# Kernel tuning notes

Hardware: AMD Instinct MI355X
Metric: run time of the kernel (lower is better)

The kernel has to match this reference:

```python
import math
import jax, jax.numpy as jnp
from jax import lax

D_MODEL = 1024
BATCH = 4
SEQ = 4096
DEPTH = 2

BRANCH_WIDTH = 512
N_BRANCH = 3
S5_GROUP = 16
S5_GROUPS = BRANCH_WIDTH // S5_GROUP
S5_STATE = 64
S5_DT_MIN = 1e-3
S5_DT_MAX = 1e-1
S5_EIG_MAX = -1e-4
HG_HEADS = 4
HG_DK = 128
HG_DV = BRANCH_WIDTH // HG_HEADS
HG_KEY_WIDTH = HG_HEADS * HG_DK
HG_CHUNK = 64
RG_BLOCKS = 8
RG_BLOCK = BRANCH_WIDTH // RG_BLOCKS
RG_C = 8.0
CONV_WIDTH = 4
D_FF = 2816
EPS = 1e-6
IN_SPLIT_SIZES = (BRANCH_WIDTH, HG_KEY_WIDTH, HG_KEY_WIDTH, BRANCH_WIDTH, BRANCH_WIDTH, BRANCH_WIDTH, BRANCH_WIDTH)
IN_TOTAL = BRANCH_WIDTH + 2 * HG_KEY_WIDTH + 2 * BRANCH_WIDTH + 2 * BRANCH_WIDTH + N_BRANCH * D_MODEL


def rms_norm(x, w):
    xf = x.astype(jnp.float32)
    y = xf * lax.rsqrt(jnp.mean(xf * xf, axis=-1, keepdims=True) + EPS)
    return (y * w.astype(jnp.float32)).astype(x.dtype)


def swiglu(h, w_gate, w_up, w_down):
    return (jax.nn.silu(h @ w_gate) * (h @ w_up)) @ w_down


def _complex_affine_combine(e1, e2):
    a1r, a1i, b1r, b1i = e1
    a2r, a2i, b2r, b2i = e2
    return (a2r * a1r - a2i * a1i,
            a2r * a1i + a2i * a1r,
            a2r * b1r - a2i * b1i + b2r,
            a2r * b1i + a2i * b1r + b2i)


def _real_affine_combine(e1, e2):
    a1, b1 = e1
    a2, b2 = e2
    return (a2 * a1, a2 * b1 + b2)


def s5_mixer(u, lam_re, lam_im, log_dt, b_re, b_im, c_re, c_im, d_skip, glu_w, glu_b):
    f32 = jnp.float32
    bsz, seq, _ = u.shape
    uf = u.astype(f32)
    ug = uf.reshape(bsz, seq, S5_GROUPS, S5_GROUP)
    lr = jnp.minimum(lam_re.astype(f32), S5_EIG_MAX)
    li = lam_im.astype(f32)
    dt = jnp.exp(log_dt.astype(f32))[:, None]
    mag = jnp.exp(lr * dt)
    ar = mag * jnp.cos(li * dt)
    ai = mag * jnp.sin(li * dt)
    den = lr * lr + li * li
    fr = ((ar - 1.0) * lr + ai * li) / den
    fi = (ai * lr - (ar - 1.0) * li) / den
    br, bi = b_re.astype(f32), b_im.astype(f32)
    bbr = fr[..., None] * br - fi[..., None] * bi
    bbi = fr[..., None] * bi + fi[..., None] * br
    bu_r = jnp.einsum('blgc,gpc->blgp', ug, bbr)
    bu_i = jnp.einsum('blgc,gpc->blgp', ug, bbi)
    a_r = jnp.broadcast_to(ar, bu_r.shape)
    a_i = jnp.broadcast_to(ai, bu_i.shape)
    _, _, xr, xi = lax.associative_scan(_complex_affine_combine, (a_r, a_i, bu_r, bu_i), axis=1)
    y = (jnp.einsum('blgp,gcp->blgc', xr, c_re.astype(f32))
         - jnp.einsum('blgp,gcp->blgc', xi, c_im.astype(f32)))
    y = y.reshape(bsz, seq, BRANCH_WIDTH) + d_skip.astype(f32) * uf
    z = jax.nn.gelu(y)
    out = z * jax.nn.sigmoid(z @ glu_w.astype(f32) + glu_b.astype(f32))
    return out.astype(u.dtype)


def hgrn2_mixer(q, z_f, v, g, lb, norm_w):
    f32 = jnp.float32
    bsz, seq, _ = q.shape
    n_chunks = seq // HG_CHUNK
    lb = lb.astype(f32).reshape(HG_HEADS, HG_DK)
    qh = jax.nn.silu(q.astype(f32)).reshape(bsz, seq, HG_HEADS, HG_DK)
    zf = z_f.astype(f32).reshape(bsz, seq, HG_HEADS, HG_DK)
    log_f = jnp.log(lb + (1.0 - lb) * jax.nn.sigmoid(zf))
    kh = (1.0 - lb) * jax.nn.sigmoid(-zf)
    vh = v.astype(f32).reshape(bsz, seq, HG_HEADS, HG_DV)

    def to_chunks(t):
        return t.reshape(bsz, n_chunks, HG_CHUNK, HG_HEADS, t.shape[-1]).transpose(1, 0, 3, 2, 4)

    causal = jnp.tril(jnp.ones((HG_CHUNK, HG_CHUNK), dtype=bool))[:, :, None]

    def chunk_step(state, inp):
        qc, kc, vc, lfc = inp
        b = jnp.cumsum(lfc, axis=2)
        o_inter = jnp.einsum('bhcd,bhde->bhce', qc * jnp.exp(b), state)
        diff = b[:, :, :, None, :] - b[:, :, None, :, :]
        decay = jnp.where(causal, jnp.exp(jnp.where(causal, diff, 0.0)), 0.0)
        scores = jnp.einsum('bhtd,bhtsd,bhsd->bhts', qc, decay, kc)
        o_intra = jnp.einsum('bhts,bhse->bhte', scores, vc)
        b_last = b[:, :, -1:, :]
        new_state = (jnp.exp(b_last[:, :, 0, :])[..., None] * state
                     + jnp.einsum('bhsd,bhse->bhde', kc * jnp.exp(b_last - b), vc))
        return new_state, o_inter + o_intra

    s0 = jnp.zeros((bsz, HG_HEADS, HG_DK, HG_DV), f32)
    _, o = lax.scan(chunk_step, s0, (to_chunks(qh), to_chunks(kh), to_chunks(vh), to_chunks(log_f)))
    o = o.transpose(1, 0, 3, 2, 4).reshape(bsz, seq, HG_HEADS, HG_DV)
    o = o * lax.rsqrt(jnp.mean(o * o, axis=-1, keepdims=True) + EPS)
    o = o * norm_w.astype(f32).reshape(HG_HEADS, HG_DV)
    out = o.reshape(bsz, seq, BRANCH_WIDTH) * jax.nn.silu(g.astype(f32))
    return out.astype(q.dtype)


def rglru_mixer(xb, gate, conv_w, conv_b, wa, ba, wx, bx, lam):
    f32 = jnp.float32
    bsz, seq, _ = xb.shape
    xc = lax.conv_general_dilated(
        xb, conv_w[:, None, :], window_strides=(1,), padding=[(CONV_WIDTH - 1, 0)],
        dimension_numbers=('NWC', 'WIO', 'NWC'), feature_group_count=BRANCH_WIDTH) + conv_b
    xcf = xc.astype(f32)
    xblk = xcf.reshape(bsz, seq, RG_BLOCKS, RG_BLOCK)
    r = jax.nn.sigmoid(jnp.einsum('blhi,hij->blhj', xblk, wa.astype(f32)).reshape(bsz, seq, BRANCH_WIDTH) + ba.astype(f32))
    i = jax.nn.sigmoid(jnp.einsum('blhi,hij->blhj', xblk, wx.astype(f32)).reshape(bsz, seq, BRANCH_WIDTH) + bx.astype(f32))
    log_a = -RG_C * jax.nn.softplus(-lam.astype(f32)) * r
    a = jnp.exp(log_a)
    b = jnp.sqrt(-jnp.expm1(2.0 * log_a)) * (i * xcf)
    _, hseq = lax.associative_scan(_real_affine_combine, (a, b), axis=1)
    return (hseq * jax.nn.gelu(gate.astype(f32))).astype(xb.dtype)


def hybrid_mixer(h, w_in, branch_proj, w_out,
                 s5_lambda_re, s5_lambda_im, s5_log_dt, s5_b_re, s5_b_im, s5_c_re, s5_c_im,
                 s5_d, s5_glu_w, s5_glu_b, hg_lb, hg_norm_w,
                 rg_conv_w, rg_conv_b, rg_wa, rg_ba, rg_wx, rg_bx, rg_lambda):
    bsz, seq, _ = h.shape
    proj = h @ w_in
    points, acc = [], 0
    for s in IN_SPLIT_SIZES:
        acc += s
        points.append(acc)
    u_a, q_b, f_b, v_b, g_b, x_c, gate_c, gate_merge = jnp.split(proj, points, axis=-1)
    y_a = s5_mixer(u_a, s5_lambda_re, s5_lambda_im, s5_log_dt, s5_b_re, s5_b_im,
                   s5_c_re, s5_c_im, s5_d, s5_glu_w, s5_glu_b)
    y_b = hgrn2_mixer(q_b, f_b, v_b, g_b, hg_lb, hg_norm_w)
    y_c = rglru_mixer(x_c, gate_c, rg_conv_w, rg_conv_b, rg_wa, rg_ba, rg_wx, rg_bx, rg_lambda)
    branches = jnp.stack([y_a, y_b, y_c], axis=2)
    up = jnp.einsum('blnw,nwd->blnd', branches, branch_proj)
    gates = jax.nn.sigmoid(gate_merge.astype(jnp.float32)).reshape(bsz, seq, N_BRANCH, D_MODEL)
    merged = jnp.sum(gates * up.astype(jnp.float32), axis=2).astype(h.dtype)
    return merged @ w_out


def setup_inputs(seed: int = 0) -> dict:
    key = jax.random.key(seed)
    ks = jax.random.split(key, 32)
    f32 = jnp.float32

    def nrm(k, shape, scale):
        return jax.random.normal(k, shape, f32) * scale

    x = nrm(ks[0], (BATCH, SEQ, D_MODEL), 1.0)
    norm_w = 1.0 + nrm(ks[1], (DEPTH, 3, D_MODEL), 0.02)
    final_norm_w = 1.0 + nrm(ks[2], (D_MODEL,), 0.02)
    ffn_gate = nrm(ks[3], (DEPTH, 2, D_MODEL, D_FF), D_MODEL ** -0.5)
    ffn_up = nrm(ks[4], (DEPTH, 2, D_MODEL, D_FF), D_MODEL ** -0.5)
    ffn_down = nrm(ks[5], (DEPTH, 2, D_FF, D_MODEL), D_FF ** -0.5)
    w_in = nrm(ks[6], (DEPTH, D_MODEL, IN_TOTAL), D_MODEL ** -0.5)
    branch_proj = nrm(ks[7], (DEPTH, N_BRANCH, BRANCH_WIDTH, D_MODEL), BRANCH_WIDTH ** -0.5)
    w_out = nrm(ks[8], (DEPTH, D_MODEL, D_MODEL), D_MODEL ** -0.5)
    s5_lambda_re = -0.5 + nrm(ks[9], (DEPTH, S5_GROUPS, S5_STATE), 0.01)
    s5_lambda_im = (math.pi * jnp.arange(S5_STATE, dtype=f32)) + nrm(ks[10], (DEPTH, S5_GROUPS, S5_STATE), 0.01)
    s5_log_dt = jax.random.uniform(ks[11], (DEPTH, S5_GROUPS), f32, math.log(S5_DT_MIN), math.log(S5_DT_MAX))
    s5_b_re = nrm(ks[12], (DEPTH, S5_GROUPS, S5_STATE, S5_GROUP), (2.0 * S5_GROUP) ** -0.5)
    s5_b_im = nrm(ks[13], (DEPTH, S5_GROUPS, S5_STATE, S5_GROUP), (2.0 * S5_GROUP) ** -0.5)
    s5_c_re = nrm(ks[14], (DEPTH, S5_GROUPS, S5_GROUP, S5_STATE), S5_STATE ** -0.5)
    s5_c_im = nrm(ks[15], (DEPTH, S5_GROUPS, S5_GROUP, S5_STATE), S5_STATE ** -0.5)
    s5_d = nrm(ks[16], (DEPTH, BRANCH_WIDTH), 1.0)
    s5_glu_w = nrm(ks[17], (DEPTH, BRANCH_WIDTH, BRANCH_WIDTH), BRANCH_WIDTH ** -0.5)
    s5_glu_b = nrm(ks[18], (DEPTH, BRANCH_WIDTH), 0.01)
    hg_lb_logits = 1.0 + nrm(ks[19], (DEPTH, HG_KEY_WIDTH), 0.1)
    hg_norm_w = 1.0 + nrm(ks[20], (DEPTH, BRANCH_WIDTH), 0.02)
    rg_conv_w = nrm(ks[21], (DEPTH, CONV_WIDTH, BRANCH_WIDTH), CONV_WIDTH ** -0.5)
    rg_conv_b = nrm(ks[22], (DEPTH, BRANCH_WIDTH), 0.01)
    rg_wa = nrm(ks[23], (DEPTH, RG_BLOCKS, RG_BLOCK, RG_BLOCK), RG_BLOCK ** -0.5)
    rg_ba = nrm(ks[24], (DEPTH, BRANCH_WIDTH), 0.01)
    rg_wx = nrm(ks[25], (DEPTH, RG_BLOCKS, RG_BLOCK, RG_BLOCK), RG_BLOCK ** -0.5)
    rg_bx = nrm(ks[26], (DEPTH, BRANCH_WIDTH), 0.01)
    a_c = jax.random.uniform(ks[27], (DEPTH, BRANCH_WIDTH), f32, 0.9, 0.999)
    s = a_c ** (1.0 / RG_C)
    rg_lambda = jnp.log(s) - jnp.log1p(-s)
    return {'x': x, 'norm_w': norm_w, 'final_norm_w': final_norm_w,
            'ffn_gate': ffn_gate, 'ffn_up': ffn_up, 'ffn_down': ffn_down,
            'w_in': w_in, 'branch_proj': branch_proj, 'w_out': w_out,
            's5_lambda_re': s5_lambda_re, 's5_lambda_im': s5_lambda_im, 's5_log_dt': s5_log_dt,
            's5_b_re': s5_b_re, 's5_b_im': s5_b_im, 's5_c_re': s5_c_re, 's5_c_im': s5_c_im,
            's5_d': s5_d, 's5_glu_w': s5_glu_w, 's5_glu_b': s5_glu_b,
            'hg_lb_logits': hg_lb_logits, 'hg_norm_w': hg_norm_w,
            'rg_conv_w': rg_conv_w, 'rg_conv_b': rg_conv_b, 'rg_wa': rg_wa, 'rg_ba': rg_ba,
            'rg_wx': rg_wx, 'rg_bx': rg_bx, 'rg_lambda': rg_lambda}


def reference(x, norm_w, final_norm_w, ffn_gate, ffn_up, ffn_down, w_in, branch_proj, w_out,
              s5_lambda_re, s5_lambda_im, s5_log_dt, s5_b_re, s5_b_im, s5_c_re, s5_c_im,
              s5_d, s5_glu_w, s5_glu_b, hg_lb_logits, hg_norm_w,
              rg_conv_w, rg_conv_b, rg_wa, rg_ba, rg_wx, rg_bx, rg_lambda):
# ... rest of the reference not shown
```

## Files before the change

### kernel.hip

```cpp
#include <hip/hip_runtime.h>
#include <hip/hip_cooperative_groups.h>
#include <cstdio>
#include <cstdint>
namespace cg = cooperative_groups;
namespace pg8 {
#define PG8_LAS __attribute__((address_space(3)))
typedef unsigned short bf16_t;
typedef short bf16x8 __attribute__((ext_vector_type(8)));
typedef float f32x4 __attribute__((ext_vector_type(4)));
typedef unsigned u32x4 __attribute__((ext_vector_type(4)));
constexpr int BM = 256, BK = 64, HALF = 128, HTB = HALF * BK * 2  , STAGE_BYTES = 8 * HTB, NXCD = 8, WGM = 8;

__host__ __device__ __forceinline__ int lds_byte(int r, int c) { const int st = (r >> 4) * 2 + (c >> 5), rr = r & 15, cc = c & 31, ob = rr * 64 + cc * 2; return st * 1024 + (ob ^ (((ob >> 9) & 1) << 5)); }
__host__ __device__ __forceinline__ void stage_rc(int b, int& R, int& C) { const int st = b / 1024, sb = b % 1024, swz = sb ^ (((sb >> 9) & 1) << 5); R = (st >> 1) * 16 + swz / 64; C = (st & 1) * 32 + (swz % 64) / 2; }
__host__ __device__ __forceinline__ int perm32(int rho) { const int n = rho >> 4, i = rho & 15; return 8 * (i >> 2) + 4 * n + (i & 3); }

struct Unit { int pm, pn, sg; };
struct Gemm { const bf16_t* A; const bf16_t* Bt; int M, N, K, lda; int so0, so1, so2, bseg; };

struct StaticOrder {
    int nM, nN, nwg, G, c, nseg;
    __host__ __device__ void init(int M, int N, int G_, int c_, int nseg_ = 1) { nM = M / BM; nN = N / BM; nwg = nM * nN; G = G_; c = c_; nseg = nseg_; }
    __host__ __device__ bool next(int i, Unit& u) const {
        const int ib = i / nseg; u.sg = i - ib * nseg;
// ... 18 lines not shown
    const size_t kstep = (size_t)(BK * 2);
    const size_t hstepA = (size_t)HALF * g.lda * 2, hstepB = (size_t)HALF * K * 2;
    const size_t tstepA = 2 * hstepA, tstepB = 2 * hstepB;
    const unsigned ldsw = (unsigned)wid * 1024u;
    const int aoff = lds_byte(wr * 64 + fr, fq * 8), boff = lds_byte(wc * 32 + fr, fq * 8);
#define PG8_SA(b, h) (((b) * 2 + (h)) * HTB)
#define PG8_SB(b, h) ((4 + (b) * 2 + (h)) * HTB)
#define PG8_STAGE(bufoff, gbase, voff) do { _Pragma("unroll") for (int _i = 0; _i < 2; ++_i) \
        __builtin_amdgcn_global_load_lds((const unsigned*)((const char*)(gbase) + (voff)[_i]), (PG8_LAS unsigned*)(lds + (bufoff) + ldsw + _i * 8192), 16, 0, 0); } while (0)
#define PG8_LDA(dst, b, h) do { _Pragma("unroll") for (int m = 0; m < 4; ++m) _Pragma("unroll") for (int k = 0; k < 2; ++k) dst[m][k] = *(const PG8_LAS bf16x8*)(lds + PG8_SA(b, h) + aoff + m * 2048 + k * 1024); } while (0)
#define PG8_LDB(dst, b, h) do { _Pragma("unroll") for (int n = 0; n < 2; ++n) _Pragma("unroll") for (int k = 0; k < 2; ++k) dst[n][k] = *(const PG8_LAS bf16x8*)(lds + PG8_SB(b, h) + boff + n * 2048 + k * 1024); } while (0)
#define PG8_MMA(ai, bj, At, Bt) do { __builtin_amdgcn_s_setprio(1); _Pragma("unroll") for (int m = 0; m < 4; ++m) _Pragma("unroll") for (int n = 0; n < 2; ++n) _Pragma("unroll") for (int k = 0; k < 2; ++k) \
        acc[ai][bj][m][n] = __builtin_amdgcn_mfma_f32_16x16x32_bf16(Bt[n][k], At[m][k], acc[ai][bj][m][n], 0, 0, 0); __builtin_amdgcn_s_setprio(0); } while (0)
#define PG8_WAIT_V(n) asm volatile("s_waitcnt vmcnt(" #n ")" ::: "memory")
#define PG8_WAIT_L(n) asm volatile("s_waitcnt lgkmcnt(" #n ")" ::: "memory")
#define PG8_BAR __builtin_amdgcn_s_barrier()
#define PG8_SCHED __builtin_amdgcn_sched_barrier(0)
    Unit cur, nxt; int ui = 0;
    if (!S.next(0, cur)) return;
    f32x4 acc[2][2][4][2];
#pragma unroll
    for (int a = 0; a < 2; ++a)
#pragma unroll
        for (int b = 0; b < 2; ++b)
#pragma unroll
            for (int m = 0; m < 4; ++m)
#pragma unroll
                for (int n = 0; n < 2; ++n) acc[a][b][m][n] = (f32x4){0.f, 0.f, 0.f, 0.f};
    bf16x8 At[4][2], B0[2][2], B1[2][2];
#define PG8_SO(u) ((size_t)((u).sg == 0 ? g.so0 : ((u).sg == 1 ? g.so1 : g.so2)))
    const char* cA = (const char*)g.A + (size_t)cur.pm * tstepA + PG8_SO(cur); const char* cB = (const char*)g.Bt + (size_t)cur.pn * tstepB + (size_t)cur.sg * g.bseg;
    S.a_ready(cur);
    if constexpr (SP2) {
        PG8_STAGE(PG8_SB(0, 0), cB, voffB); PG8_STAGE(PG8_SB(0, 1), cB + hstepB, voffB); PG8_STAGE(PG8_SA(0, 0), cA, voffA); PG8_STAGE(PG8_SA(0, 1), cA + hstepA, voffA);
        if (wr == 1) PG8_BAR;
        PG8_WAIT_V(2); PG8_BAR;
        PG8_STAGE(PG8_SB(1, 0), cB + kstep, voffB); PG8_STAGE(PG8_SA(1, 0), cA + kstep, voffA); PG8_STAGE(PG8_SB(1, 1), cB + hstepB + kstep, voffB);
        PG8_WAIT_V(6); PG8_BAR;
    } else {
        PG8_STAGE(PG8_SB(0, 0), cB, voffB); PG8_STAGE(PG8_SA(0, 0), cA, voffA); PG8_STAGE(PG8_SB(0, 1), cB + hstepB, voffB); PG8_STAGE(PG8_SA(0, 1), cA + hstepA, voffA);
        if (wr == 1) PG8_BAR;
        PG8_WAIT_V(4); PG8_BAR;
        PG8_STAGE(PG8_SB(1, 0), cB + kstep, voffB); PG8_STAGE(PG8_SA(1, 0), cA + kstep, voffA); PG8_STAGE(PG8_SB(1, 1), cB + hstepB + kstep, voffB);
        PG8_WAIT_V(6); PG8_BAR;
    }
    for (;;) {
        const bool has_next = S.next(ui + 1, nxt);
        const char* nA = has_next ? (const char*)g.A + (size_t)nxt.pm * tstepA + PG8_SO(nxt) : cA; const char* nB = has_next ? (const char*)g.Bt + (size_t)nxt.pn * tstepB + (size_t)nxt.sg * g.bseg : cB;
        for (int t = 0; t < nt; t += 2) {
            const bool last = (t == nt - 2);
            const char* a1 = cA + (size_t)(t + 1) * kstep;
            const char* a2 = last ? nA : cA + (size_t)(t + 2) * kstep; const char* b2 = last ? nB : cB + (size_t)(t + 2) * kstep;
            const char* a3 = a2 + kstep; const char* b3 = b2 + kstep;
            if (last && has_next) S.a_ready(nxt);
            if constexpr (SP2) {
            PG8_LDB(B0, 0, 0); PG8_LDB(B1, 0, 1); PG8_SCHED; PG8_LDA(At, 0, 0); PG8_STAGE(PG8_SA(1, 1), a1 + hstepA, voffA);
            PG8_WAIT_V(8); PG8_WAIT_L(0); PG8_BAR; PG8_MMA(0, 0, At, B0); PG8_MMA(0, 1, At, B1); PG8_BAR; PG8_SCHED;
            PG8_LDA(At, 0, 1); PG8_STAGE(PG8_SB(0, 0), b2, voffB); PG8_STAGE(PG8_SB(0, 1), b2 + hstepB, voffB); PG8_STAGE(PG8_SA(0, 0), a2, voffA);
            PG8_WAIT_V(8); PG8_WAIT_L(0); PG8_BAR; PG8_MMA(1, 0, At, B0); PG8_MMA(1, 1, At, B1); PG8_BAR; PG8_SCHED;
            PG8_LDB(B0, 1, 0); PG8_LDB(B1, 1, 1); PG8_SCHED; PG8_LDA(At, 1, 0); PG8_STAGE(PG8_SA(0, 1), a2 + hstepA, voffA);
            PG8_WAIT_V(8); PG8_WAIT_L(0); PG8_BAR; PG8_MMA(0, 0, At, B0); PG8_MMA(0, 1, At, B1); PG8_BAR; PG8_SCHED;
            PG8_LDA(At, 1, 1); PG8_STAGE(PG8_SB(1, 0), b3, voffB); PG8_STAGE(PG8_SB(1, 1), b3 + hstepB, voffB); PG8_STAGE(PG8_SA(1, 0), a3, voffA);
            PG8_WAIT_V(8); PG8_WAIT_L(0); PG8_BAR; PG8_MMA(1, 0, At, B0); PG8_MMA(1, 1, At, B1); PG8_BAR; PG8_SCHED;
            } else {
            PG8_LDB(B0, 0, 0); PG8_SCHED; PG8_LDA(At, 0, 0); PG8_STAGE(PG8_SA(1, 1), a1 + hstepA, voffA);
            PG8_WAIT_L(8); PG8_BAR; PG8_WAIT_L(0); PG8_MMA(0, 0, At, B0); PG8_BAR; PG8_SCHED;
            PG8_LDB(B1, 0, 1); PG8_STAGE(PG8_SB(0, 0), b2, voffB);
            PG8_BAR; PG8_WAIT_L(0); PG8_MMA(0, 1, At, B1); PG8_BAR;
            PG8_LDA(At, 0, 1); PG8_STAGE(PG8_SA(0, 0), a2, voffA);
            PG8_BAR; PG8_WAIT_L(0); PG8_MMA(1, 0, At, B0); PG8_BAR; PG8_SCHED;
            PG8_STAGE(PG8_SB(0, 1), b2 + hstepB, voffB);
            PG8_WAIT_V(6); PG8_BAR; PG8_MMA(1, 1, At, B1); PG8_BAR;
            PG8_LDB(B0, 1, 0); PG8_SCHED; PG8_LDA(At, 1, 0); PG8_STAGE(PG8_SA(0, 1), a2 + hstepA, voffA);
            PG8_WAIT_L(8); PG8_BAR; PG8_WAIT_L(0); PG8_MMA(0, 0, At, B0); PG8_BAR; PG8_SCHED;
            PG8_LDB(B1, 1, 1); PG8_STAGE(PG8_SB(1, 0), b3, voffB);
            PG8_BAR; PG8_WAIT_L(0); PG8_MMA(0, 1, At, B1); PG8_BAR;
            PG8_LDA(At, 1, 1); PG8_STAGE(PG8_SA(1, 0), a3, voffA);
            PG8_BAR; PG8_WAIT_L(0); PG8_MMA(1, 0, At, B0); PG8_BAR; PG8_SCHED;
            PG8_STAGE(PG8_SB(1, 1), b3 + hstepB, voffB);
            PG8_WAIT_V(6); PG8_BAR; PG8_MMA(1, 1, At, B1); PG8_BAR;
            }
        }
        if constexpr (ALIGN_EPI) { if (wr == 0) PG8_BAR; }
        if constexpr (!Epi::AFTER_DRAIN) { E(acc, cur, wr, wc, fr, fq); S.done(cur); }
        if (!has_next) break;
#pragma unroll
        for (int a = 0; a < 2; ++a)
#pragma unroll
            for (int b = 0; b < 2; ++b)
#pragma unroll
                for (int m = 0; m < 4; ++m)
#pragma unroll
                    for (int n = 0; n < 2; ++n) acc[a][b][m][n] = (f32x4){0.f, 0.f, 0.f, 0.f};
        cur = nxt; cA = nA; cB = nB; ++ui;
        if constexpr (ALIGN_EPI) { if (wr == 1) PG8_BAR; }
    }
    PG8_WAIT_V(0);
    if constexpr (!ALIGN_EPI) { if (wr == 0) PG8_BAR; }
    PG8_BAR;
    if constexpr (Epi::AFTER_DRAIN) { E.fused(acc, cur, wr, wc, fr, fq, lds, wid, lane); S.done(cur); }
#undef PG8_SO
#undef PG8_SA
#undef PG8_SB
#undef PG8_STAGE
#undef PG8_LDA
#undef PG8_LDB
#undef PG8_MMA
#undef PG8_WAIT_V
#undef PG8_WAIT_L
#undef PG8_BAR
#undef PG8_SCHED
}
}


typedef unsigned short bf16;
typedef pg8::bf16x8 bf16x8;
typedef pg8::f32x4 f32x4;
typedef pg8::u32x4 u32x4;
typedef unsigned u32x2 __attribute__((ext_vector_type(2)));
typedef float f32x2 __attribute__((ext_vector_type(2)));
constexpr int NTOK = 16384, DM = 1024, DFF = 2816;
constexpr int PW = 3584, GMW = 3072;
constexpr int UA_OFF = 0, Q_OFF = 512, F_OFF = 1024, V_OFF = 1536, G_OFF = 2048, XC_OFF = 2560, GC_OFF = 3072;
constexpr size_t MiB = 1u << 20;
constexpr size_t WS_LB = 0, WS_AR = 8192, WS_AI = 16384, WS_BBT = 65536, WS_CM = 512 * 1024, WS_DEC = 1 * MiB, WS_AGG = 2 * MiB, WS_SLOC = 4 * MiB,
                 WS_W = 8 * MiB, WS_HB = 28 * MiB, WS_PROJ = 60 * MiB, WS_R = 172 * MiB, WS_IX = 188 * MiB, WS_HGS = 204 * MiB, WS_GM = 172 * MiB, WS_ACT = 172 * MiB, WS_WI0 = 260 * MiB, WS_TEAM = 268 * MiB, WS_TEAMX = 268 * MiB + 475136, WS_END = 268 * MiB + 475136 + 1024 + 3456 * 4;
constexpr size_t W_GU = 0, W_D = (size_t)7602176;
constexpr size_t W_GMW = 0, W_BP = (size_t)3072 * 1024, W_WO = W_BP + (size_t)3 * 1024 * 512, W_GLU = W_WO + (size_t)1024 * 1024;
static_assert((W_GLU + 512 * 512) <= W_D && (W_D + (size_t)1024 * 2816) * 2 <= 20 * MiB && (size_t)5632 * 1024 <= W_D, "W region");
constexpr int LDS_PHASE = 143360;
constexpr int LDS_BYTES = LDS_PHASE + 64;
constexpr size_t WS_BAR = 268 * MiB + 475136 + 1024;
constexpr size_t CTL_BYTES = 475136 + 1024 + 3456 * 4;
constexpr int NPH = 29;

typedef __bf16 bf16x2_t __attribute__((ext_vector_type(2)));
__device__ __forceinline__ unsigned pk2(float lo, float hi) { f32x2 v = {lo, hi}; bf16x2_t b = __builtin_convertvector(v, bf16x2_t); return __builtin_bit_cast(unsigned, b); }
__device__ __forceinline__ unsigned f2bf(float f) { return pk2(f, 0.f) & 0xffffu; }
__device__ __forceinline__ float bf2f(unsigned h) { return __builtin_bit_cast(float, h << 16); }
__device__ __forceinline__ float rcp_(float x) { return __builtin_amdgcn_rcpf(x); }
__device__ __forceinline__ float sigm(float x) { return rcp_(1.f + __expf(-x)); }
__device__ __forceinline__ float silu_(float x) { return x * sigm(x); }
__device__ __forceinline__ float gelu_(float x) { return x * sigm(1.5957691216057308f * (x + 0.044715f * x * x * x)); }
__device__ __forceinline__ void load8(const bf16* p, float (&v)[8]) {
    const u32x4 w = *(const u32x4*)p;
#pragma unroll
    for (int i = 0; i < 4; ++i) { v[2 * i] = __builtin_bit_cast(float, w[i] << 16); v[2 * i + 1] = __builtin_bit_cast(float, w[i] & 0xffff0000u); }
}
__device__ __forceinline__ void store8(bf16* p, const float (&v)[8]) {
    u32x4 w; w.x = pk2(v[0], v[1]); w.y = pk2(v[2], v[3]); w.z = pk2(v[4], v[5]); w.w = pk2(v[6], v[7]); *(u32x4*)p = w;
}
__device__ __forceinline__ float wave_sum(float v) {
#pragma unroll
    for (int o = 1; o < 64; o <<= 1) v += __shfl_xor(v, o);
    return v;
}
#define LBAR() do { asm volatile("s_waitcnt lgkmcnt(0)" ::: "memory"); __builtin_amdgcn_s_barrier(); asm volatile("" ::: "memory"); } while (0)
#define MFMA16(a, b, c) __builtin_amdgcn_mfma_f32_16x16x32_bf16((a), (b), (c), 0, 0, 0)

struct Epi {
    static constexpr bool PERM = true, AFTER_DRAIN = false;
    int mode; bf16* O; int ldc; float* X; const float* Xsrc; float scale; const bf16* aux; int ldaux; const float* vec; int first;
    __device__ __forceinline__ void operator()(const f32x4 (&acc)[2][2][4][2], const pg8::Unit& u, int wr, int wc, int fr, int fq) const {
        const int row0 = u.pm * 256 + wr * 64 + fr, cl = wc * 32 + 8 * fq;
        if (mode == 0) {
#pragma unroll
            for (int ai = 0; ai < 2; ++ai)
#pragma unroll
                for (int m = 0; m < 4; ++m) { const int row = row0 + ai * 128 + m * 16; float v[8];
#pragma unroll
                    for (int n = 0; n < 2; ++n)
#pragma unroll
                        for (int j = 0; j < 4; ++j) v[n * 4 + j] = silu_(acc[ai][0][m][n][j]) * acc[ai][1][m][n][j];
                    store8(O + (size_t)row * ldc + u.pn * 128 + cl, v); }
        } else if (mode == 1) {
#pragma unroll
            for (int ai = 0; ai < 2; ++ai)
#pragma unroll
                for (int m = 0; m < 4; ++m) { const int row = row0 + ai * 128 + m * 16;
#pragma unroll
                    for (int bj = 0; bj < 2; ++bj) { const size_t off = (size_t)row * DM + u.pn * 256 + bj * 128 + cl; float* p = X + off; const float* ps = Xsrc + off;
#pragma unroll
                        for (int n = 0; n < 2; ++n) { f32x4 o = *(const f32x4*)(ps + 4 * n); o = o + acc[ai][bj][m][n] * scale; *(f32x4*)(p + 4 * n) = o; } } }
        } else if (mode == 2) {
            const int seg = u.pn >> 1;
#define PROJ_EPI(EXPR) \
            _Pragma("unroll") for (int bj = 0; bj < 2; ++bj) { const int c0 = u.pn * 256 + bj * 128 + cl; \
                _Pragma("unroll") for (int ai = 0; ai < 2; ++ai) _Pragma("unroll") for (int m = 0; m < 4; ++m) { const int row = row0 + ai * 128 + m * 16; float v[8]; \
                    _Pragma("unroll") for (int n = 0; n < 2; ++n) _Pragma("unroll") for (int j = 0; j < 4; ++j) { const float a = acc[ai][bj][m][n][j]; const int i8 = n * 4 + j; (void)i8; v[n * 4 + j] = (EXPR); } \
                    store8(O + (size_t)row * PW + c0, v); } }
            if (seg == 1 || seg == 4) { PROJ_EPI(silu_(a)) }
            else if (seg == 6) { PROJ_EPI(gelu_(a)) }
            else if (seg == 2) {
#pragma unroll
                for (int bj = 0; bj < 2; ++bj) { const int c0 = u.pn * 256 + bj * 128 + cl; float lb[8];
#pragma unroll
                    for (int i = 0; i < 8; ++i) lb[i] = vec[c0 - F_OFF + i];
#pragma unroll
                    for (int ai = 0; ai < 2; ++ai)
#pragma unroll
                        for (int m = 0; m < 4; ++m) { const int row = row0 + ai * 128 + m * 16; float v[8];
#pragma unroll
                            for (int i = 0; i < 8; ++i) { const float a = acc[ai][bj][m][i >> 2][i & 3]; v[i] = __logf(lb[i] + (1.f - lb[i]) * sigm(a)); }
                            store8(O + (size_t)row * PW + c0, v); } }
            } else { PROJ_EPI(a) }
#undef PROJ_EPI
        } else if (mode == 3) {
#pragma unroll
            for (int bj = 0; bj < 2; ++bj) { const int c0 = u.pn * 256 + bj * 128 + cl; float bb[8];
#pragma unroll
                for (int i = 0; i < 8; ++i) bb[i] = vec[c0 + i];
#pragma unroll
                for (int ai = 0; ai < 2; ++ai)
#pragma unroll
                    for (int m = 0; m < 4; ++m) { const int row = row0 + ai * 128 + m * 16; float z[8], v[8]; load8(aux + (size_t)row * ldaux + c0, z);
#pragma unroll
                        for (int n = 0; n < 2; ++n)
#pragma unroll
                            for (int j = 0; j < 4; ++j) v[n * 4 + j] = z[n * 4 + j] * sigm(acc[ai][bj][m][n][j] + bb[n * 4 + j]);
                        store8(O + (size_t)row * ldc + c0, v); } }
        } else if (mode == 4) {
#pragma unroll
            for (int bj = 0; bj < 2; ++bj) { const int c0 = u.pn * 256 + bj * 128 + cl;
#pragma unroll
                for (int ai = 0; ai < 2; ++ai)
#pragma unroll
                    for (int m = 0; m < 4; ++m) { const int row = row0 + ai * 128 + m * 16; float v[8];
#pragma unroll
                        for (int n = 0; n < 2; ++n)
#pragma unroll
                            for (int j = 0; j < 4; ++j) v[n * 4 + j] = sigm(acc[ai][bj][m][n][j]);
                        store8(O + (size_t)row * ldc + c0, v); } }
        } else {
            const bf16* gate = aux + (size_t)u.sg * DM; const int first_ = (u.sg == 0);
#pragma unroll
            for (int bj = 0; bj < 2; ++bj) { const int c0 = u.pn * 256 + bj * 128 + cl;
#pragma unroll
                for (int ai = 0; ai < 2; ++ai)
#pragma unroll
                    for (int m = 0; m < 4; ++m) { const int row = row0 + ai * 128 + m * 16; float gt[8], v[8]; load8(gate + (size_t)row * ldaux + c0, gt);
                        if (first_) {
#pragma unroll
                            for (int i = 0; i < 8; ++i) v[i] = 0.f; } else load8(O + (size_t)row * ldc + c0, v);
#pragma unroll
                        for (int n = 0; n < 2; ++n)
#pragma unroll
                            for (int j = 0; j < 4; ++j) v[n * 4 + j] += gt[n * 4 + j] * acc[ai][bj][m][n][j];
                        store8(O + (size_t)row * ldc + c0, v); } }
        }
    }
};

typedef const __attribute__((address_space(1))) float* inptr_t;
typedef const __attribute__((address_space(4))) inptr_t* KArgP;
struct Ctx {
    KArgP kin; float* X; unsigned char* ws;
    __device__ __forceinline__ const float* in(int k) const { return (const float*)kin[k]; }
    float *LB, *AR, *AI, *DEC, *AGG, *SLOC; bf16 *BBT, *CM, *W, *HB, *PROJ, *R, *IX, *HGS, *GM;
};

__device__ __forceinline__ void norm_rows(const float* src, float* cpy, const float* w, bf16* dst, int gw, int NGW, int mend, int lane) {
    f32x4 wv[4];
#pragma unroll
    for (int j = 0; j < 4; ++j) wv[j] = ((const f32x4*)w)[lane + 64 * j];
    for (int m0 = gw; m0 < mend; m0 += 2 * NGW) {
        const int m1 = (m0 + NGW < mend) ? m0 + NGW : m0;
        const f32x4* xr0 = (const f32x4*)(src + (size_t)m0 * DM) + lane; const f32x4* xr1 = (const f32x4*)(src + (size_t)m1 * DM) + lane; f32x4 v[2][4]; float s0 = 0.f, s1 = 0.f;
#pragma unroll
        for (int j = 0; j < 4; ++j) { v[0][j] = xr0[64 * j]; v[1][j] = xr1[64 * j]; }
#pragma unroll
        for (int j = 0; j < 4; ++j) { s0 += (v[0][j].x * v[0][j].x + v[0][j].y * v[0][j].y) + (v[0][j].z * v[0][j].z + v[0][j].w * v[0][j].w);
                                      s1 += (v[1][j].x * v[1][j].x + v[1][j].y * v[1][j].y) + (v[1][j].z * v[1][j].z + v[1][j].w * v[1][j].w); }
        s0 = wave_sum(s0); s1 = wave_sum(s1);
#pragma unroll
        for (int rr = 0; rr < 2; ++rr) { const int m = rr ? m1 : m0; if (rr && m1 == m0) break; const float rstd = __builtin_amdgcn_rsqf((rr ? s1 : s0) * (1.f / DM) + 1e-6f);
            if (cpy) { f32x4* c = (f32x4*)(cpy + (size_t)m * DM) + lane;
#pragma unroll
                for (int j = 0; j < 4; ++j) c[64 * j] = v[rr][j]; }
            u32x2* o = (u32x2*)(dst + (size_t)m * DM) + lane;
#pragma unroll
            for (int j = 0; j < 4; ++j) { u32x2 pp; pp.x = pk2(v[rr][j].x * rstd * wv[j].x, v[rr][j].y * rstd * wv[j].y); pp.y = pk2(v[rr][j].z * rstd * wv[j].z, v[rr][j].w * rstd * wv[j].w); o[64 * j] = pp; } }
    }
}
__device__ __forceinline__ void final_norm_rows(float* X, const float* w, int gw, int NGW, int mend, int lane) {
    f32x4 wv[4];
#pragma unroll
    for (int j = 0; j < 4; ++j) wv[j] = ((const f32x4*)w)[lane + 64 * j];
    for (int m = gw; m < mend; m += NGW) {
        f32x4* xr = (f32x4*)(X + (size_t)m * DM) + lane; f32x4 v[4]; float s = 0.f;
#pragma unroll
        for (int j = 0; j < 4; ++j) { v[j] = xr[64 * j]; s += (v[j].x * v[j].x + v[j].y * v[j].y) + (v[j].z * v[j].z + v[j].w * v[j].w); }
        s = wave_sum(s); const float rstd = __builtin_amdgcn_rsqf(s * (1.f / DM) + 1e-6f);
#pragma unroll
        for (int j = 0; j < 4; ++j) xr[64 * j] = v[j] * rstd * wv[j];
    }
}
__device__ __forceinline__ void transpose_item(const float* W, int N, bf16* WT, int ldt, int k0, int n0, int dst_row0, float* scr, int lane) {
    float rg_[32];
#pragma unroll
    for (int i = 0; i < 32; ++i) rg_[i] = W[(size_t)(k0 + 2 * i + (lane >> 5)) * N + n0 + (lane & 31)];
#pragma unroll
    for (int i = 0; i < 32; ++i) scr[(2 * i + (lane >> 5)) * 33 + (lane & 31)] = rg_[i];
    asm volatile("s_waitcnt lgkmcnt(0)" ::: "memory");
    const int c = lane & 7;
#pragma unroll
    for (int j = 0; j < 4; ++j) { const int n = (lane >> 3) + 8 * j; const float* s = scr + (8 * c) * 33 + n;
        u32x4 o; o.x = pk2(s[0 * 33], s[1 * 33]); o.y = pk2(s[2 * 33], s[3 * 33]); o.z = pk2(s[4 * 33], s[5 * 33]); o.w = pk2(s[6 * 33], s[7 * 33]);
        *(u32x4*)(WT + (size_t)(dst_row0 + n) * ldt + k0 + 8 * c) = o; }
    asm volatile("s_waitcnt lgkmcnt(0)" ::: "memory");
}
__device__ __forceinline__ void convert_ffn(const Ctx& C, int l, int j, float* scr, int gw, int NGW, int lane, int part) {
    const float* Wg = C.in(3) + (size_t)(l * 2 + j) * DM * DFF; const float* Wu = C.in(4) + (size_t)(l * 2 + j) * DM * DFF; const float* Wd = C.in(5) + (size_t)(l * 2 + j) * DFF * DM;
    for (int it = (part ? 2816 : 0) + gw; it < (part ? 3 * 1408 : 2816); it += NGW) {
        if (it < 2816) { const int up = it >= 1408, r = it - up * 1408, kb = r / 88, nb = r % 88, n0 = 32 * nb;
            transpose_item(up ? Wu : Wg, DFF, C.W + W_GU, DM, 64 * kb, n0, (n0 >> 7) * 256 + (n0 & 127) + up * 128, scr, lane); }
        else { const int r = it - 2816, kb = r >> 5, nb = r & 31; transpose_item(Wd, DM, C.W + W_D, DFF, 64 * kb, 32 * nb, 32 * nb, scr, lane); }
    }
}
__device__ __forceinline__ void convert_mixer(const Ctx& C, int l, float* scr, int gw, int NGW, int lane, int part) {
    if (part == 0) {
        for (int r = gw; r < 1792; r += NGW) { const int kb = r / 112, nb = r % 112; transpose_item(C.in(6) + (size_t)l * DM * 6656, 6656, (bf16*)(C.ws + WS_WI0), DM, 64 * kb, 32 * nb, 32 * nb, scr, lane); }
        return;
    }
    for (int it = gw; it < 1536 + 768 + 512 + 128; it += NGW) {
        int r = it;
        if (r < 1536) { const int kb = r / 96, nb = 112 + r % 96; transpose_item(C.in(6) + (size_t)l * DM * 6656, 6656, C.W + W_GMW, DM, 64 * kb, 32 * nb, 32 * nb - PW, scr, lane); continue; } r -= 1536;
        if (r < 768) { const int n = r >> 8, q = r & 255, kb = q >> 5, nb = q & 31; transpose_item(C.in(7) + (size_t)(l * 3 + n) * 512 * DM, DM, C.W + W_BP + (size_t)n * DM * 512, 512, 64 * kb, 32 * nb, 32 * nb, scr, lane); continue; } r -= 768;
        if (r < 512) { const int kb = r >> 5, nb = r & 31; transpose_item(C.in(8) + (size_t)l * DM * DM, DM, C.W + W_WO, DM, 64 * kb, 32 * nb, 32 * nb, scr, lane); continue; } r -= 512;
        { const int kb = r >> 4, nb = r & 15; transpose_item(C.in(17) + (size_t)l * 512 * 512, 512, C.W + W_GLU, 512, 64 * kb, 32 * nb, 32 * nb, scr, lane); }
    }
}
__device__ __forceinline__ void make_tables(const Ctx& C, int l, int gtid) {
// ... 276 lines not shown
__device__ __forceinline__ unsigned xb_xcc_id() { return (unsigned)__builtin_amdgcn_s_getreg((3 << 11) | 20) & 0xFu; }
#define XB_SPIN(cond, bar) do { unsigned _sp = 0; while (cond) { __builtin_amdgcn_s_sleep(1); \
    if ((++_sp & 255u) == 0u) { if (xb_ld(&(bar)[XB_TMO])) break; if (_sp > XB_SPIN_CAP) { atomicAdd(&(bar)[XB_TMO], 1u); break; } } } } while (0)

struct XcdBarrier {
    unsigned* bar; unsigned x;
    volatile LAS unsigned* st;
};

__device__ __forceinline__ XcdBarrier xcd_barrier_post(unsigned* bar, volatile LAS unsigned* st) {
    XcdBarrier b; b.bar = bar; b.x = xb_xcc_id(); b.st = st;
    if (threadIdx.x == 0) (void)xb_add(&bar[XB_XCNT(b.x)], 1u);
    return b;
}
__device__ __forceinline__ void xcd_barrier_complete(unsigned* bar, unsigned x, unsigned& nloc, unsigned& nx) {
    const unsigned G = gridDim.x * gridDim.y * gridDim.z;
    unsigned sum, cnt, mine, sp = 0u;
    for (;;) {
        sum = 0u; cnt = 0u; mine = 0u;
#pragma unroll
        for (unsigned j = 0; j < 16; ++j) { const unsigned c = xb_ld(&bar[XB_XCNT(j)]); sum += c; cnt += (c > 0u) ? 1u : 0u; mine = (j == x) ? c : mine; }
        if (sum == G) break;
        __builtin_amdgcn_s_sleep(1);
        if ((++sp & 255u) == 0u) { if (xb_ld(&bar[XB_TMO])) break; if (sp > XB_SPIN_CAP) { atomicAdd(&bar[XB_TMO], 1u); break; } }
    }
    nloc = mine > 0u ? mine : 1u; nx = cnt > 0u ? cnt : 1u;
}

__device__ __forceinline__ void xcd_barrier(const XcdBarrier& b) {
    asm volatile("s_waitcnt vmcnt(0)" ::: "memory");
    __syncthreads();
    if (threadIdx.x == 0) {
        unsigned* bar = b.bar;
        __builtin_amdgcn_s_waitcnt(0);
        unsigned nloc = b.st[0], nx = b.st[1];
        if (nloc == 0u) { xcd_barrier_complete(bar, b.x, nloc, nx); b.st[0] = nloc; b.st[1] = nx; }
        const unsigned old = xb_add(&bar[XB_XSUB(b.x)], 1u);
        const unsigned gen = old / nloc;
        if (old + 1u == (gen + 1u) * nloc) {
            __builtin_amdgcn_fence(__ATOMIC_RELEASE, "agent");
            asm volatile("s_waitcnt vmcnt(0)" ::: "memory");
            const unsigned og = xb_add(&bar[XB_TOP], 1u);
            const unsigned tg = og / nx;
            if (og + 1u == (tg + 1u) * nx) xb_add(&bar[XB_TOPGEN], 1u);
            else XB_SPIN(xb_ld(&bar[XB_TOPGEN]) == tg, bar);
            __builtin_amdgcn_fence(__ATOMIC_ACQUIRE, "agent");
            xb_add(&bar[XB_XGEN(b.x)], 1u);
            asm volatile("s_waitcnt vmcnt(0)" ::: "memory");
        } else {
            XB_SPIN(xb_ld(&bar[XB_XGEN(b.x)]) == gen, bar);
            __builtin_amdgcn_fence(__ATOMIC_ACQUIRE, "agent");
            asm volatile("s_waitcnt vmcnt(0)" ::: "memory");
        }
    }
    __syncthreads();
}

__device__ __forceinline__ void team_sync(unsigned* word, int tid, int same_xcd) {
    asm volatile("s_waitcnt vmcnt(0)" ::: "memory");
    __syncthreads();
    if (tid == 0) {
        if (!same_xcd) { __builtin_amdgcn_fence(__ATOMIC_RELEASE, "agent"); asm volatile("s_waitcnt vmcnt(0)" ::: "memory"); }
        (void)xb_add(word, 1u);
        unsigned sp = 0u;
        while (xb_ld(word) < 4u) { __builtin_amdgcn_s_sleep(1); if (++sp > (1u << 22)) break; }
        __builtin_amdgcn_fence(__ATOMIC_ACQUIRE, "agent");
        asm volatile("s_waitcnt vmcnt(0)" ::: "memory");
    }
    __syncthreads();
}

struct Args { const float* in[28]; float* out; unsigned char* ws; int ph_lo, ph_hi; };
__global__ void __launch_bounds__(512, 2) fwd_megakernel(Args args) {
    extern __shared__ __attribute__((aligned(16))) unsigned char lds[];
    cg::grid_group grid = cg::this_grid();
    PG8_LAS unsigned char* ldsl = (PG8_LAS unsigned char*)lds;
    if (threadIdx.x < 16) ((volatile LAS unsigned*)(ldsl + LDS_PHASE))[threadIdx.x] = 0u;
    __syncthreads();
    int team_same = 0;
    XcdBarrier xbar = xcd_barrier_post((unsigned*)(args.ws + WS_BAR), (volatile LAS unsigned*)(ldsl + LDS_PHASE));
    if (threadIdx.x == 0) __hip_atomic_store((unsigned*)(args.ws + WS_TEAMX) + blockIdx.x, xbar.x + 1u, __ATOMIC_RELAXED, __HIP_MEMORY_SCOPE_AGENT);
    if (args.ph_hi > 1000) grid.sync();
    for (int ph = args.ph_lo; ph < args.ph_hi; ++ph) {
        if (ph == args.ph_lo + 1) xcd_barrier(xbar);
        else if (ph > args.ph_lo + 1) {
            const int sp_ = (ph - 1) % 14, lp_ = (ph - 1) / 14;
            if (ph == args.ph_lo + 3 && gridDim.x == 256) {
                const unsigned* tx = (const unsigned*)(args.ws + WS_TEAMX); const int c0 = blockIdx.x & 63; unsigned same = 1u;
                const unsigned me = xb_ld((unsigned*)tx + blockIdx.x);
#pragma unroll
                for (int k = 0; k < 4; ++k) same &= (xb_ld((unsigned*)tx + c0 + 64 * k) == me) ? 1u : 0u;
                team_same = __builtin_amdgcn_readfirstlane((int)(same & (me != 0u ? 1u : 0u)));
            }
            if (gridDim.x == 256 && (sp_ == 2 || sp_ == 3 || sp_ == 8 || sp_ == 9 || sp_ == 13)) {
                const int c_ = blockIdx.x, pm_ = 8 * (c_ & 7) + ((c_ >> 3) & 7);
                team_sync((unsigned*)(args.ws + WS_TEAM) + (size_t)(ph * 64 + pm_) * 64, threadIdx.x, team_same);
            } else xcd_barrier(xbar);
        }
        int tid = threadIdx.x; asm volatile("" : "+v"(tid));
        int bid = blockIdx.x, G = gridDim.x; asm volatile("" : "+s"(bid), "+s"(G));
        __attribute__((address_space(1))) unsigned char* wsg = (__attribute__((address_space(1))) unsigned char*)args.ws; asm volatile("" : "+s"(wsg)); unsigned char* ws = (unsigned char*)wsg;
        Ctx C;
        { KArgP kb = (KArgP)__builtin_amdgcn_kernarg_segment_ptr(); asm volatile("" : "+s"(kb)); C.kin = kb; }
        C.X = args.out; C.ws = ws;
        C.LB = (float*)(ws + WS_LB); C.AR = (float*)(ws + WS_AR); C.AI = (float*)(ws + WS_AI); C.DEC = (float*)(ws + WS_DEC); C.AGG = (float*)(ws + WS_AGG); C.SLOC = (float*)(ws + WS_SLOC);
        C.BBT = (bf16*)(ws + WS_BBT); C.CM = (bf16*)(ws + WS_CM); C.W = (bf16*)(ws + WS_W); C.HB = (bf16*)(ws + WS_HB); C.PROJ = (bf16*)(ws + WS_PROJ);
        C.R = (bf16*)(ws + WS_R); C.IX = (bf16*)(ws + WS_IX); C.HGS = (bf16*)(ws + WS_HGS); C.GM = (bf16*)(ws + WS_GM);
        const int lane = tid & 63, wave = __builtin_amdgcn_readfirstlane(tid >> 6);
        const int gw = bid * 8 + wave, NGW = G * 8, gtid = bid * 512 + tid;
        float* scr = (float*)(lds + wave * 16384);
        const bool team_ = (G == 256);
        const int prow_ = (8 * (bid & 7) + ((bid >> 3) & 7)) * 256 + (bid >> 6) * 64 + wave * 8;
        if (ph == NPH - 1) { if (team_) final_norm_rows(C.X, C.in(2), prow_, 1, prow_ + 8, lane); else final_norm_rows(C.X, C.in(2), gw, NGW, NTOK, lane); continue; }
        const int l = ph / 14, s = ph % 14;
        int ngemm = 0;
        if (s == 0 || s == 11) {
            const int j = (s == 0) ? 0 : 1;
            if (team_ && s == 0 && l > 0) norm_rows(C.X, nullptr, C.in(1) + (l * 3) * DM, C.HB, prow_, 1, prow_ + 8, lane);
            else norm_rows((l == 0 && s == 0) ? C.in(0) : C.X, nullptr, C.in(1) + (l * 3 + (j ? 2 : 0)) * DM, C.HB, gw, NGW, NTOK, lane);
            convert_ffn(C, l, j, scr, gw, NGW, lane, 0);
        } else if (s == 3) {
            if (team_) norm_rows(C.X, nullptr, C.in(1) + (l * 3 + 1) * DM, C.HB, prow_, 1, prow_ + 8, lane);
            else norm_rows(C.X, nullptr, C.in(1) + (l * 3 + 1) * DM, C.HB, gw, NGW, NTOK, lane);
            if (!team_) { convert_mixer(C, l, scr, gw, NGW, lane, 0); make_tables(C, l, gtid); }
        } else if (s == 5) {
            { unsigned xw[5]; if (bid < 2048) rg1_load(C, bid, tid, xw);
              for (int it = bid; it < 2048; it += G) rg1_item(C, lds, l, it, tid, wave, lane, it == bid || (G & 7) != 0, xw, it + G); }
            for (int it = bid; it < 256; it += G) s5_chunk<false>(C, lds, l, it, tid, wave, lane);
            for (int it = bid; it < 1024; it += G) hg1_item(C, lds, it, tid, wave, lane);
        } else if (s == 6) {
            for (int it = bid; it < 256; it += G) rgc_item(C, l, it, tid);
            for (int idx = gtid; idx < 131072; idx += G * 512) hg2_elem(C, idx);
            for (int it = bid; it < 256; it += G) s5_chunk<true>(C, lds, l, it, tid, wave, lane);
        } else if (s == 7) {
            if (G == 256) { const int nit = (bid < 128) ? 3 : 5, base = (bid < 128) ? bid * 3 : 384 + (bid - 128) * 5;
                for (int k = 0; k < nit; ++k) hg3_item(C, lds, l, base + k, tid, wave, lane); }
            else for (int it = bid; it < 1024; it += G) hg3_item(C, lds, l, it, tid, wave, lane);
            ngemm = 1;
        }
        else ngemm = 1;
        for (int gi = 0; gi < ngemm; ++gi) {
            pg8::Gemm g; int nseg = 1; Epi E; E.mode = 0; E.O = nullptr; E.ldc = 0; E.X = C.X; E.Xsrc = (l == 0 && s == 2) ? C.in(0) : C.X; E.scale = 1.f; E.aux = nullptr; E.ldaux = 0; E.vec = nullptr; E.first = 0;
            if (s == 1 || s == 12) { g = pg8::Gemm{C.HB, C.W + W_GU, NTOK, 2 * DFF, DM, DM, 0, 0, 0, 0}; E.mode = 0; E.O = (bf16*)(ws + WS_ACT); E.ldc = DFF; }
            else if (s == 2 || s == 13) { g = pg8::Gemm{(bf16*)(ws + WS_ACT), C.W + W_D, NTOK, DM, DFF, DFF, 0, 0, 0, 0}; E.mode = 1; E.scale = 0.5f; }
            else if (s == 4) { g = pg8::Gemm{C.HB, (bf16*)(ws + WS_WI0), NTOK, PW, DM, DM, 0, 0, 0, 0}; E.mode = 2; E.O = C.PROJ; E.ldc = PW; E.vec = C.LB; }
            else if (s == 7) { g = pg8::Gemm{C.PROJ + UA_OFF, C.W + W_GLU, NTOK, 512, 512, PW, 0, 0, 0, 0}; E.mode = 3; E.O = C.PROJ + XC_OFF; E.ldc = PW; E.aux = C.PROJ + UA_OFF; E.ldaux = PW; E.vec = C.in(18) + l * 512; }
            else if (s == 8) { g = pg8::Gemm{C.HB, C.W + W_GMW, NTOK, GMW, DM, DM, 0, 0, 0, 0}; E.mode = 4; E.O = C.GM; E.ldc = GMW; }
            else if (s == 9) { g = pg8::Gemm{C.PROJ, C.W + W_BP, NTOK, DM, 512, PW, XC_OFF * 2, Q_OFF * 2, GC_OFF * 2, DM * 512 * 2};
                E.mode = 5; E.O = C.HB; E.ldc = DM; E.aux = C.GM; E.ldaux = GMW; nseg = 3; }
            else { g = pg8::Gemm{C.HB, C.W + W_WO, NTOK, DM, DM, DM, 0, 0, 0, 0}; E.mode = 1; E.scale = 1.f; }
            pg8::StaticOrder S; S.init(g.M, g.N, G, bid, nseg);
            pg8::gemm_phase<Epi, pg8::StaticOrder, true, true>(ldsl, g, S, E, tid);
            __syncthreads();
        }
        if (s == 1 || s == 12 || s == 4) {
            int tid2 = threadIdx.x, bid2 = blockIdx.x, G2 = gridDim.x; asm volatile("" : "+v"(tid2)); asm volatile("" : "+s"(bid2), "+s"(G2));
            if (bid2 >= (G2 >> 1)) { const int wv2 = __builtin_amdgcn_readfirstlane(tid2 >> 6), hw = (bid2 - (G2 >> 1)) * 8 + wv2, HNW = (G2 - (G2 >> 1)) * 8; float* scr2 = (float*)(lds + wv2 * 16384);
                if (s == 4) convert_mixer(C, l, scr2, hw, HNW, tid2 & 63, 1); else convert_ffn(C, l, s == 1 ? 0 : 1, scr2, hw, HNW, tid2 & 63, 1);
                if (s == 1 && G2 == 256) { convert_mixer(C, l, scr2, hw, HNW, tid2 & 63, 0); make_tables(C, l, (bid2 - (G2 >> 1)) * 512 + tid2); } }
        }
    }
}

extern "C" void kernel_launch(void* const* d_in, const int* in_sizes, int n_in, void* d_out, int out_size, void* d_ws, size_t ws_size, hipStream_t stream) {
    static int grid = 0;
    if (grid == 0) {
        if (n_in != 28 || out_size != NTOK * DM || ws_size < WS_END) { fprintf(stderr, "kernel_launch: unexpected shapes (n_in %d out %d ws %zu)\n", n_in, out_size, ws_size); grid = -1; return; }
        int dev = 0, cus = 0, per_cu = 0;
        hipGetDevice(&dev); hipDeviceGetAttribute(&cus, hipDeviceAttributeMultiprocessorCount, dev);
        hipFuncSetAttribute((const void*)fwd_megakernel, hipFuncAttributeMaxDynamicSharedMemorySize, LDS_BYTES);
        hipOccupancyMaxActiveBlocksPerMultiprocessor(&per_cu, (const void*)fwd_megakernel, 512, LDS_BYTES);
        if (per_cu < 1 || cus < 1) { fprintf(stderr, "kernel_launch: occupancy query says %d blocks per CU (%d CUs)\n", per_cu, cus); grid = -1; return; }
        grid = cus;
    }
    if (grid < 0) return;
    if (hipMemsetAsync((char*)d_ws + WS_TEAM, 0, CTL_BYTES, stream) != hipSuccess) { fprintf(stderr, "kernel_launch: hipMemsetAsync of the control words failed\n"); return; }
    Args a{};
    for (int i = 0; i < 28; ++i) a.in[i] = (const float*)d_in[i];
    a.out = (float*)d_out; a.ws = (unsigned char*)d_ws; a.ph_lo = 0; a.ph_hi = NPH;
    void* kargs[] = {&a};
    hipError_t e = hipLaunchCooperativeKernel((const void*)fwd_megakernel, dim3(grid), dim3(512), kargs, LDS_BYTES, stream);
    if (e != hipSuccess) fprintf(stderr, "cooperative launch failed: %s (grid %d)\n", hipGetErrorString(e), grid);
}
```

Before: 2.315 ms.

## Fuse final RMSNorm into last FFN down-projection epilogue via team sync

Adds a drain-time epilogue mode for the last layer's FFN down-projection GEMM. It applies the residual add, computes per-row partial sums of squares, and exchanges them through a workspace buffer with a team barrier. It then writes the final RMSNorm output directly. This removes the separate final-norm phase, which is now skipped for the 256-block grid. The cost is an extra cross-workgroup synchronisation inside the GEMM epilogue and a switch from compile-time to runtime epilogue dispatch.

```diff
diff --git a/kernel.hip b/kernel.hip
--- a/kernel.hip
+++ b/kernel.hip
@@ -124,7 +124,7 @@
             }
         }
         if constexpr (ALIGN_EPI) { if (wr == 0) PG8_BAR; }
-        if constexpr (!Epi::AFTER_DRAIN) { E(acc, cur, wr, wc, fr, fq); S.done(cur); }
+        if (!E.drain()) { E(acc, cur, wr, wc, fr, fq); S.done(cur); }
         if (!has_next) break;
 #pragma unroll
         for (int a = 0; a < 2; ++a)
@@ -140,7 +140,7 @@
     PG8_WAIT_V(0);
     if constexpr (!ALIGN_EPI) { if (wr == 0) PG8_BAR; }
     PG8_BAR;
-    if constexpr (Epi::AFTER_DRAIN) { E.fused(acc, cur, wr, wc, fr, fq, lds, wid, lane); S.done(cur); }
+    if (E.drain()) { E.fused(acc, cur, wr, wc, fr, fq, lds, wid, lane); S.done(cur); }
 #undef PG8_SO
 #undef PG8_SA
 #undef PG8_SB
@@ -167,7 +167,7 @@
 constexpr int UA_OFF = 0, Q_OFF = 512, F_OFF = 1024, V_OFF = 1536, G_OFF = 2048, XC_OFF = 2560, GC_OFF = 3072;
 constexpr size_t MiB = 1u << 20;
 constexpr size_t WS_LB = 0, WS_AR = 8192, WS_AI = 16384, WS_BBT = 65536, WS_CM = 512 * 1024, WS_DEC = 1 * MiB, WS_AGG = 2 * MiB, WS_SLOC = 4 * MiB,
-                 WS_W = 8 * MiB, WS_HB = 28 * MiB, WS_PROJ = 60 * MiB, WS_R = 172 * MiB, WS_IX = 188 * MiB, WS_HGS = 204 * MiB, WS_GM = 172 * MiB, WS_ACT = 172 * MiB, WS_WI0 = 260 * MiB, WS_TEAM = 268 * MiB, WS_TEAMX = 268 * MiB + 475136, WS_END = 268 * MiB + 475136 + 1024 + 3456 * 4;
+                 WS_W = 8 * MiB, WS_HB = 28 * MiB, WS_PROJ = 60 * MiB, WS_R = 172 * MiB, WS_IX = 188 * MiB, WS_HGS = 204 * MiB, WS_GM = 172 * MiB, WS_ACT = 172 * MiB, WS_WI0 = 260 * MiB, WS_TEAM = 268 * MiB, WS_TEAMX = 268 * MiB + 475136, WS_SSQ = 268 * MiB + 524288, WS_END = 268 * MiB + 524288 + 262144;
 constexpr size_t W_GU = 0, W_D = (size_t)7602176;
 constexpr size_t W_GMW = 0, W_BP = (size_t)3072 * 1024, W_WO = W_BP + (size_t)3 * 1024 * 512, W_GLU = W_WO + (size_t)1024 * 1024;
 static_assert((W_GLU + 512 * 512) <= W_D && (W_D + (size_t)1024 * 2816) * 2 <= 20 * MiB && (size_t)5632 * 1024 <= W_D, "W region");
@@ -201,9 +201,11 @@
 #define LBAR() do { asm volatile("s_waitcnt lgkmcnt(0)" ::: "memory"); __builtin_amdgcn_s_barrier(); asm volatile("" ::: "memory"); } while (0)
 #define MFMA16(a, b, c) __builtin_amdgcn_mfma_f32_16x16x32_bf16((a), (b), (c), 0, 0, 0)
 
+__device__ __forceinline__ void team_sync(unsigned* word, int tid, int same_xcd);
 struct Epi {
     static constexpr bool PERM = true, AFTER_DRAIN = false;
-    int mode; bf16* O; int ldc; float* X; const float* Xsrc; float scale; const bf16* aux; int ldaux; const float* vec; int first;
+    int mode; bf16* O; int ldc; float* X; const float* Xsrc; float scale; const bf16* aux; int ldaux; const float* vec; int first; float* ssq; unsigned* tword; int same;
+    __device__ __forceinline__ bool drain() const { return mode == 6; }
     __device__ __forceinline__ void operator()(const f32x4 (&acc)[2][2][4][2], const pg8::Unit& u, int wr, int wc, int fr, int fq) const {
         const int row0 = u.pm * 256 + wr * 64 + fr, cl = wc * 32 + 8 * fq;
         if (mode == 0) {
@@ -291,6 +293,34 @@
                             for (int j = 0; j < 4; ++j) v[n * 4 + j] += gt[n * 4 + j] * acc[ai][bj][m][n][j];
                         store8(O + (size_t)row * ldc + c0, v); } }
         }
+    }
+    __device__ __forceinline__ void fused(f32x4 (&acc)[2][2][4][2], const pg8::Unit& u, int wr, int wc, int fr, int fq, PG8_LAS unsigned char* lds, int wid, int lane) const {
+        PG8_LAS float* P = (PG8_LAS float*)lds;
+        const int row0 = u.pm * 256 + wr * 64 + fr, cl = wc * 32 + 8 * fq;
+#pragma unroll
+        for (int ai = 0; ai < 2; ++ai)
+#pragma unroll
+            for (int m = 0; m < 4; ++m) { const int row = row0 + ai * 128 + m * 16; float ss = 0.f;
+#pragma unroll
+                for (int bj = 0; bj < 2; ++bj) { const float* ps = Xsrc + (size_t)row * DM + u.pn * 256 + bj * 128 + cl;
+#pragma unroll
+                    for (int n = 0; n < 2; ++n) { f32x4 o = *(const f32x4*)(ps + 4 * n); o = o + acc[ai][bj][m][n] * scale; acc[ai][bj][m][n] = o; ss += (o.x * o.x + o.y * o.y) + (o.z * o.z + o.w * o.w); } }
+                ss += __shfl_xor(ss, 16); ss += __shfl_xor(ss, 32);
+                if (fq == 0) P[(ai * 128 + wr * 64 + m * 16 + fr) * 4 + wc] = ss;
+                if (m & 1) asm volatile("" ::: "memory"); }
+        __syncthreads();
+        const int t = wid * 64 + lane;
+        if (t < 256) { const float a = P[t * 4 + 0], b = P[t * 4 + 1], c = P[t * 4 + 2], d = P[t * 4 + 3]; ssq[(size_t)(u.pm * 256 + t) * 4 + u.pn] = (a + b) + (c + d); }
+        team_sync(tword, t, same);
+#pragma unroll
+        for (int ai = 0; ai < 2; ++ai)
+#pragma unroll
+            for (int m = 0; m < 4; ++m) { const int row = row0 + ai * 128 + m * 16; const f32x4 q4 = *(const f32x4*)(ssq + (size_t)row * 4);
+                const float rstd = __builtin_amdgcn_rsqf(((q4.x + q4.y) + (q4.z + q4.w)) * (1.f / DM) + 1e-6f);
+#pragma unroll
+                for (int bj = 0; bj < 2; ++bj) { const int col = u.pn * 256 + bj * 128 + cl; float* po = X + (size_t)row * DM + col;
+#pragma unroll
+                    for (int n = 0; n < 2; ++n) { const f32x4 wv = *(const f32x4*)(vec + col + 4 * n); *(f32x4*)(po + 4 * n) = acc[ai][bj][m][n] * rstd * wv; } } }
     }
 };
 
@@ -733,6 +763,7 @@
     if (threadIdx.x == 0) __hip_atomic_store((unsigned*)(args.ws + WS_TEAMX) + blockIdx.x, xbar.x + 1u, __ATOMIC_RELAXED, __HIP_MEMORY_SCOPE_AGENT);
     if (args.ph_hi > 1000) grid.sync();
     for (int ph = args.ph_lo; ph < args.ph_hi; ++ph) {
+        if (ph == NPH - 1 && gridDim.x == 256) continue;
         if (ph == args.ph_lo + 1) xcd_barrier(xbar);
         else if (ph > args.ph_lo + 1) {
             const int sp_ = (ph - 1) % 14, lp_ = (ph - 1) / 14;
@@ -791,9 +822,10 @@
         }
         else ngemm = 1;
         for (int gi = 0; gi < ngemm; ++gi) {
-            pg8::Gemm g; int nseg = 1; Epi E; E.mode = 0; E.O = nullptr; E.ldc = 0; E.X = C.X; E.Xsrc = (l == 0 && s == 2) ? C.in(0) : C.X; E.scale = 1.f; E.aux = nullptr; E.ldaux = 0; E.vec = nullptr; E.first = 0;
+            pg8::Gemm g; int nseg = 1; Epi E; E.mode = 0; E.O = nullptr; E.ldc = 0; E.X = C.X; E.Xsrc = (l == 0 && s == 2) ? C.in(0) : C.X; E.scale = 1.f; E.aux = nullptr; E.ldaux = 0; E.vec = nullptr; E.first = 0; E.ssq = (float*)(ws + WS_SSQ); E.tword = (unsigned*)(ws + WS_TEAM) + (size_t)(28 * 64 + (8 * (bid & 7) + ((bid >> 3) & 7))) * 64; E.same = team_same;
             if (s == 1 || s == 12) { g = pg8::Gemm{C.HB, C.W + W_GU, NTOK, 2 * DFF, DM, DM, 0, 0, 0, 0}; E.mode = 0; E.O = (bf16*)(ws + WS_ACT); E.ldc = DFF; }
-            else if (s == 2 || s == 13) { g = pg8::Gemm{(bf16*)(ws + WS_ACT), C.W + W_D, NTOK, DM, DFF, DFF, 0, 0, 0, 0}; E.mode = 1; E.scale = 0.5f; }
+            else if (s == 2 || s == 13) { g = pg8::Gemm{(bf16*)(ws + WS_ACT), C.W + W_D, NTOK, DM, DFF, DFF, 0, 0, 0, 0}; E.mode = 1; E.scale = 0.5f;
+                if (team_ && l == 1 && s == 13) { E.mode = 6; E.vec = C.in(2); } }
             else if (s == 4) { g = pg8::Gemm{C.HB, (bf16*)(ws + WS_WI0), NTOK, PW, DM, DM, 0, 0, 0, 0}; E.mode = 2; E.O = C.PROJ; E.ldc = PW; E.vec = C.LB; }
             else if (s == 7) { g = pg8::Gemm{C.PROJ + UA_OFF, C.W + W_GLU, NTOK, 512, 512, PW, 0, 0, 0, 0}; E.mode = 3; E.O = C.PROJ + XC_OFF; E.ldc = PW; E.aux = C.PROJ + UA_OFF; E.ldaux = PW; E.vec = C.in(18) + l * 512; }
             else if (s == 8) { g = pg8::Gemm{C.HB, C.W + W_GMW, NTOK, GMW, DM, DM, 0, 0, 0, 0}; E.mode = 4; E.O = C.GM; E.ldc = GMW; }
```

New measurement: 2.294 ms. No clear change (-0.9%).
